# Kernel tuning notes

Hardware: AMD Instinct MI355X
Metric: run time of the kernel (lower is better)

Reference implementation:

```python
import math
import jax, jax.numpy as jnp
from jax import lax
import numpy as np

D_MODEL = 1024
BATCH = 16
SEQ = 4096
DEPTH = 2
DEC_BATCH = 1
DEC_SEQ = 16384

HEAD_DIM = 64
H_NA = 4
H_DIL = 6
H_GDN = 6
W_NA = H_NA * HEAD_DIM
W_DIL = H_DIL * HEAD_DIM
W_GDN = H_GDN * HEAD_DIM
GRID_W = 64
NA_KH = 8
NA_KW = 16
NA_QB = 16
NA_BAND = 32
DIL_PATTERN = ((128, 1), (512, 4), (2048, 16))
DIL_HPG = H_DIL // len(DIL_PATTERN)
BAND_Q = 64
ROPE_THETA = 10000.0
GDN_CHUNK = 64
CONV_K = 5
N_EXPERTS = 16
D_EXPERT = 2048
EC_FACTOR = 2
N_BRANCH = 3
D_IN = 3 * W_NA + 3 * W_DIL + 4 * W_GDN + 4 * H_GDN + N_BRANCH * D_MODEL
DN_ALPHA = (2 * DEPTH) ** 0.25
DN_BETA = (8 * DEPTH) ** -0.25
LN_EPS = 1e-5
NORM_EPS = 1e-6


def layer_norm(x, g, b):
    xf = x.astype(jnp.float32)
    mu = jnp.mean(xf, axis=-1, keepdims=True)
    var = jnp.mean(jnp.square(xf - mu), axis=-1, keepdims=True)
    return ((xf - mu) * lax.rsqrt(var + LN_EPS) * g + b).astype(x.dtype)


def rope(x, pos):
    half = x.shape[-1] // 2
    inv = ROPE_THETA ** (-jnp.arange(half, dtype=jnp.float32) / half)
    ang = pos.astype(jnp.float32)[:, None] * inv[None, :]
    cos, sin = jnp.cos(ang)[:, None, :], jnp.sin(ang)[:, None, :]
    x1, x2 = x[..., :half], x[..., half:]
    return jnp.concatenate([x1 * cos - x2 * sin, x1 * sin + x2 * cos], axis=-1)


def neighbourhood_attention(q, k, v, rpb):
    b, s, h, dh = q.shape
    rows = s // GRID_W
    kh = min(NA_KH, rows)
    n_cb = GRID_W // NA_QB
    r = jnp.arange(rows)
    row_idx = jnp.clip(r - kh // 2, 0, rows - kh)[:, None] + jnp.arange(kh)[None, :]
    band_start = jnp.clip(jnp.arange(n_cb) * NA_QB - (NA_BAND - NA_QB) // 2, 0, GRID_W - NA_BAND)
    col_idx = band_start[:, None] + jnp.arange(NA_BAND)[None, :]
    qc = jnp.arange(n_cb)[:, None] * NA_QB + jnp.arange(NA_QB)[None, :]
    win_start = jnp.clip(qc - NA_KW // 2, 0, GRID_W - NA_KW)
    kcol = col_idx[:, None, :]
    col_ok = (kcol >= win_start[:, :, None]) & (kcol < win_start[:, :, None] + NA_KW)
    dr = row_idx - r[:, None] + (NA_KH - 1)
    dc = jnp.clip(kcol - qc[:, :, None], -(NA_KW - 1), NA_KW - 1) + (NA_KW - 1)
    bias = rpb[:, dr[:, None, None, :, None], dc[None, :, :, None, :]]
    qg = q.astype(jnp.float32).reshape(b, rows, n_cb, NA_QB, h, dh) * dh ** -0.5
    kg = k.astype(jnp.float32).reshape(b, rows, GRID_W, h, dh)
    vg = v.astype(jnp.float32).reshape(b, rows, GRID_W, h, dh)
    gi_r, gi_c = row_idx[:, None, :, None], col_idx[None, :, None, :]
    kn = kg[:, gi_r, gi_c]
    vn = vg[:, gi_r, gi_c]
    sc = jnp.einsum('brjqhd,brjiwhd->bhrjqiw', qg, kn) + bias
    sc = jnp.where(col_ok[:, :, None, :], sc, -jnp.inf)
    p = jax.nn.softmax(sc, axis=(-2, -1))
    o = jnp.einsum('bhrjqiw,brjiwhd->brjqhd', p, vn)
    return o.reshape(b, s, h * dh)


def banded_attention(q, k, v, half):
    n, L, h, dh = q.shape
    qb = min(BAND_Q, L)
    nb = -(-L // qb)
    Lp = nb * qb
    width = qb + 2 * half
    qp = jnp.pad(q.astype(jnp.float32), ((0, 0), (0, Lp - L), (0, 0), (0, 0))).reshape(n, nb, qb, h, dh)
    pad_kv = ((0, 0), (half, Lp - L + half), (0, 0), (0, 0))
    kp = jnp.pad(k.astype(jnp.float32), pad_kv)
    vp = jnp.pad(v.astype(jnp.float32), pad_kv)
    starts = jnp.arange(nb) * qb
    kidx = starts[:, None] + jnp.arange(width)[None, :]
    kb = kp[:, kidx]
    vb = vp[:, kidx]
    qpos = starts[:, None] + jnp.arange(qb)[None, :]
    kpos = (kidx - half)[:, None, :]
    valid = (jnp.abs(qpos[:, :, None] - kpos) <= half) & (kpos >= 0) & (kpos < L)
    sc = jnp.einsum('nbqhd,nbkhd->nhbqk', qp, kb) * dh ** -0.5
    sc = jnp.where(valid, sc, -jnp.inf)
    m = jnp.max(sc, axis=-1, keepdims=True)
    p = jnp.exp(sc - m)
    den = jnp.sum(p, axis=-1)
    den_t = jnp.moveaxis(den, 1, -1)
    o = jnp.einsum('nhbqk,nbkhd->nbqhd', p, vb) / den_t[..., None]
    o = o.reshape(n, Lp, h, dh)[:, :L]
    m_t = jnp.moveaxis(m[..., 0], 1, -1).reshape(n, Lp, h)[:, :L]
    return o, m_t, den_t.reshape(n, Lp, h)[:, :L]


def dilated_attention(q, k, v):
    b, s, h, dh = q.shape
    outs, maxes, dens = [], [], []
    for g, (win, dil) in enumerate(DIL_PATTERN):
        lo, hi = g * DIL_HPG, (g + 1) * DIL_HPG
        half = win // (2 * dil)
        L = s // dil

        def to_classes(t):
            t = t[:, :, lo:hi].reshape(b, L, dil, DIL_HPG, dh)
            return jnp.swapaxes(t, 1, 2).reshape(b * dil, L, DIL_HPG, dh)

        def from_classes(t):
            rest = t.shape[2:]
            return jnp.swapaxes(t.reshape(b, dil, L, *rest), 1, 2).reshape(b, s, *rest)

        o, m, den = banded_attention(to_classes(q), to_classes(k), to_classes(v), half)
        outs.append(from_classes(o))
        maxes.append(from_classes(m))
        dens.append(from_classes(den))
    o = jnp.stack(outs)
    m = jnp.stack(maxes)
    den = jnp.stack(dens)
    wgt = den * jnp.exp(m - jnp.max(m, axis=0))
    o = jnp.sum(wgt[..., None] * o, axis=0) / jnp.sum(wgt, axis=0)[..., None]
    return o.reshape(b, s, DIL_HPG * dh)


def centred_depthwise_conv(x, w):
    c = x.shape[-1]
    return lax.conv_general_dilated(x, w[:, None, :].astype(x.dtype), window_strides=(1,),
                                    padding=[(CONV_K // 2, CONV_K // 2)],
                                    dimension_numbers=('NWC', 'WIO', 'NWC'), feature_group_count=c)


def l2_normalize(x):
    return x * lax.rsqrt(jnp.sum(jnp.square(x), axis=-1, keepdims=True) + NORM_EPS)


def gated_delta_chunked(q, k, v, beta, g):
    b, s, h, dk = q.shape
    c = GDN_CHUNK
    n = s // c

    def chunks(t):
        return jnp.moveaxis(t.reshape(b, n, c, h, -1), 3, 1)

    q = chunks(q) * dk ** -0.5
    k = chunks(k)
    v = chunks(v)
    beta = jnp.moveaxis(beta.reshape(b, n, c, h), 3, 1)
    gc = jnp.cumsum(jnp.moveaxis(g.reshape(b, n, c, h), 3, 1), axis=-1)
    incl = jnp.tril(jnp.ones((c, c), bool))
    strict = jnp.tril(jnp.ones((c, c), bool), -1)
    diff = gc[..., :, None] - gc[..., None, :]
    decay = jnp.where(incl, jnp.exp(jnp.where(incl, diff, 0.0)), 0.0)
    kb = k * beta[..., None]
    a_mat = jnp.where(strict, jnp.einsum('bhnid,bhnjd->bhnij', kb, k) * decay, 0.0)
    eye = jnp.eye(c, dtype=a_mat.dtype)
    t_mat = lax.linalg.triangular_solve(a_mat + eye, jnp.broadcast_to(eye, a_mat.shape),
                                        left_side=True, lower=True, unit_diagonal=True)
    w = jnp.einsum('bhnij,bhnjd->bhnid', t_mat, kb * jnp.exp(gc)[..., None])
    u = jnp.einsum('bhnij,bhnjd->bhnid', t_mat, v * beta[..., None])
    intra = jnp.where(incl, jnp.einsum('bhnid,bhnjd->bhnij', q, k) * decay, 0.0)
    q_dec = q * jnp.exp(gc)[..., None]
    k_dec = k * jnp.exp(gc[..., -1:] - gc)[..., None]
    g_last = jnp.exp(gc[..., -1])

    def step(state, inp):
        q_i, k_i, u_i, w_i, intra_i, gl_i = inp
        v_new = u_i - jnp.einsum('bhcd,bhde->bhce', w_i, state)
        o_i = jnp.einsum('bhcd,bhde->bhce', q_i, state) + jnp.einsum('bhij,bhje->bhie', intra_i, v_new)
        state = state * gl_i[..., None, None] + jnp.einsum('bhcd,bhce->bhde', k_i, v_new)
        return state, o_i

    xs = tuple(jnp.moveaxis(t, 2, 0) for t in (q_dec, k_dec, u, w, intra, g_last))
    state0 = jnp.zeros((b, h, dk, v.shape[-1]), q.dtype)
    _, o = lax.scan(step, state0, xs)
    o = jnp.moveaxis(jnp.moveaxis(o, 0, 2), 1, 3)
    return o.reshape(b, s, h, -1)


def gdn_branch(q, k, v, z, b_logit, a_logit, conv_w, a_log, dt_bias, norm_w):
    b, s, _ = q.shape
    qkv = jax.nn.silu(centred_depthwise_conv(jnp.concatenate([q, k, v], axis=-1), conv_w)).astype(jnp.float32)
    q, k, v = jnp.split(qkv, 3, axis=-1)
    q = l2_normalize(q.reshape(b, s, H_GDN, HEAD_DIM))
    k = l2_normalize(k.reshape(b, s, H_GDN, HEAD_DIM))
    v = v.reshape(b, s, H_GDN, HEAD_DIM)
    beta = jax.nn.sigmoid(b_logit.astype(jnp.float32)).reshape(b, s, 2, H_GDN)
    g = -jnp.exp(a_log) * jax.nn.softplus(a_logit.astype(jnp.float32).reshape(b, s, 2, H_GDN) + dt_bias)
    o_fwd = gated_delta_chunked(q, k, v, beta[:, :, 0], g[:, :, 0])
    rev = lambda t: jnp.flip(t, axis=1)
    o_bwd = rev(gated_delta_chunked(rev(q), rev(k), rev(v), rev(beta[:, :, 1]), rev(g[:, :, 1])))
    o = o_fwd + o_bwd
    o = o * lax.rsqrt(jnp.mean(jnp.square(o), axis=-1, keepdims=True) + NORM_EPS) * norm_w
    return o.reshape(b, s, W_GDN) * jax.nn.silu(z.astype(jnp.float32))


def token_mixer(x, w_in, na_rpb, conv_w, a_log, dt_bias, gdn_norm_w, w_br_na, w_br_dil, w_br_gdn, w_out):
    b, s, _ = x.shape
    proj = jnp.einsum('bsd,de->bse', x, w_in)
    sizes = (W_NA,) * 3 + (W_DIL,) * 3 + (W_GDN,) * 4 + (2 * H_GDN, 2 * H_GDN, N_BRANCH * D_MODEL)
    offsets = [int(o) for o in np.cumsum(sizes)[:-1]]
    qa, ka, va, qd, kd, vd, qc, kc, vc, zc, bc, ac, gates = jnp.split(proj, offsets, axis=-1)
    heads = lambda t, h: t.reshape(b, s, h, HEAD_DIM)
    o_na = neighbourhood_attention(heads(qa, H_NA), heads(ka, H_NA), heads(va, H_NA), na_rpb)
    pos = jnp.arange(s)
    o_dil = dilated_attention(rope(heads(qd, H_DIL).astype(jnp.float32), pos),
                              rope(heads(kd, H_DIL).astype(jnp.float32), pos), heads(vd, H_DIL))
    o_gdn = gdn_branch(qc, kc, vc, zc, bc, ac, conv_w, a_log, dt_bias, gdn_norm_w)
    gate = jax.nn.sigmoid(gates.astype(jnp.float32)).reshape(b, s, N_BRANCH, D_MODEL)
    br_na = jnp.einsum('bsw,wd->bsd', o_na.astype(x.dtype), w_br_na)
    br_dil = jnp.einsum('bsw,wd->bsd', o_dil.astype(x.dtype), w_br_dil)
    br_gdn = jnp.einsum('bsw,wd->bsd', o_gdn.astype(x.dtype), w_br_gdn)
    merged = gate[:, :, 0] * br_na + gate[:, :, 1] * br_dil + gate[:, :, 2] * br_gdn
    return jnp.einsum('bsd,de->bse', merged.astype(x.dtype), w_out)


def expert_choice_ffn(x, w_router, w_up, w_gate, w_down):
    b, s, d = x.shape
    n = b * s
    t = x.reshape(n, d)
# ... rest of the reference not shown
```

## Files before the change

kernel.hip:

```cpp
#include <hip/hip_runtime.h>
#include <stdint.h>
#include <stdio.h>

#define LAS __attribute__((address_space(3)))
#define DI __device__ __forceinline__
typedef unsigned short bf16_t;
typedef short bf16x8 __attribute__((ext_vector_type(8)));
typedef float f32x4 __attribute__((ext_vector_type(4)));
typedef float f32x2 __attribute__((ext_vector_type(2)));
typedef float f32x16 __attribute__((ext_vector_type(16)));
typedef unsigned u32x4 __attribute__((ext_vector_type(4)));
typedef unsigned u32x2 __attribute__((ext_vector_type(2)));
typedef __bf16 bf16x2v __attribute__((ext_vector_type(2)));

#ifndef MK_N_LAUNCHES
#define MK_N_LAUNCHES 1
#endif

constexpr int D = 1024, T_ALL = 81920, T_P = 65536, T_S = 16384, SLABMAX = 32768, NSLAB = 3;
constexpr int DIN = 6552, NPROJ = 6656;
constexpr int C_GATE = 0, C_QA = 3072, C_KA = 3328, C_VA = 3584, C_QD = 3840, C_KD = 4224, C_VD = 4608, C_QC = 4992, C_KC = 5376, C_VC = 5760, C_ZC = 6144;
constexpr int NE = 16, DE = 2048, CAP_P = 8192, CAP_S = 2048, CAP = CAP_P + CAP_S;
constexpr float ALPHA = 1.41421356237f, LN_EPS = 1e-5f, NORM_EPS = 1e-6f;
constexpr size_t MiB = 1u << 20;
constexpr size_t WS_CTL = 0, WS_WIN = 1 * MiB, WS_WBR = 14 * MiB, WS_WOUT = 16 * MiB, WS_WGU = 18 * MiB, WS_WD = 82 * MiB, WS_XB8 = 114 * MiB, WS_WG8 = 194 * MiB, WS_XB = 210 * MiB;
constexpr size_t WS_AFF = 370 * MiB, WS_SLOT = 375 * MiB, WS_IDX = 380 * MiB, WS_GATEV = 381 * MiB, WS_CS = 382 * MiB, WS_BIG = 386 * MiB, WS_END = 1130 * MiB;
constexpr size_t B_PROJ = 0, B_BA = 416 * MiB, B_ONA = 420 * MiB, B_ODIL = 436 * MiB, B_OGDN = 452 * MiB, B_DILP = 476 * MiB, B_DILM = 500 * MiB, B_GSCR = 502 * MiB, B_MERGEF = 502 * MiB, B_MERGED = 630 * MiB;
constexpr size_t B_XY0 = 0, B_XY1 = 160 * MiB, B_HID = 320 * MiB;
constexpr int GSTRIDE = 41216;
constexpr int LDS_BYTES = 147456;
constexpr int LDS_MISC = 145408;

DI unsigned pk2(float lo, float hi) { f32x2 v = {lo, hi}; bf16x2v b = __builtin_convertvector(v, bf16x2v); return __builtin_bit_cast(unsigned, b); }
DI unsigned pk4_fp8(float a, float b, float c, float d) {
    int w = __builtin_amdgcn_cvt_pk_fp8_f32(a, b, 0, false); w = __builtin_amdgcn_cvt_pk_fp8_f32(c, d, w, true); return (unsigned)w; }
DI float bflo(unsigned u) { return __uint_as_float(u << 16); }
DI float bfhi(unsigned u) { return __uint_as_float(u & 0xffff0000u); }
DI float frcp(float x) { return __builtin_amdgcn_rcpf(x); }
DI float frsq(float x) { return __builtin_amdgcn_rsqf(x); }
DI float sigmoidf_(float x) { return frcp(1.0f + __expf(-x)); }
DI float siluf_(float x) { return x * frcp(1.0f + __expf(-x)); }
DI float wave_sum(float v) {
#pragma unroll
    for (int o = 1; o < 64; o <<= 1) v += __shfl_xor(v, o);
    return v;
}
#define MFMA32(a, b, c) __builtin_amdgcn_mfma_f32_32x32x16_bf16((a), (b), (c), 0, 0, 0)
DI int crow(int reg, int h) { return (reg & 3) + 8 * (reg >> 2) + 4 * h; }
DI f32x16 zero16() { f32x16 z; for (int i = 0; i < 16; ++i) z[i] = 0.f; return z; }
template <int S> DI bf16x8 pack8(const f32x16& x) {
// ... 132 lines not shown
                    for (int n = 0; n < 2; ++n) acc[a][b][m][n] = (f32x4){0.f, 0.f, 0.f, 0.f};
        cur = nxt; cA = nA; cB = nB; ++ui;
    }
    PG8_WAIT_V(0);
    if (wr == 0) PG8_BAR;
    PG8_BAR;
#undef PG8_SA
#undef PG8_SB
#undef PG8_STAGE
#undef PG8_LDA
#undef PG8_LD8
#undef PG8_LDB
#undef PG8_MMA
#undef PG8_WAIT_V
#undef PG8_WAIT_L
#undef PG8_BAR
#undef PG8_SCHED
}

struct EpiInProj {
    static constexpr bool PERM = true, SEG = false, FP8 = false;
    bf16_t* O; float* BA;
    __device__ __forceinline__ void operator()(const f32x4 (&acc)[2][2][4][2], const Unit& u, int wr, int wc, int fr, int fq) const {
        const int row0 = u.pm * BM + wr * 64 + fr, col0 = 3072 + u.pn * BM + wc * 32 + 8 * fq;
        const bool sig = false, ba = (u.pn == 13) && (wc == 0) && (fq < 3);
#pragma unroll
        for (int ai = 0; ai < 2; ++ai)
#pragma unroll
            for (int m = 0; m < 4; ++m) { const int row = row0 + ai * HALF + m * 16; bf16_t* rowp = O + (size_t)row * NPROJ + col0;
#pragma unroll
                for (int bj = 0; bj < 2; ++bj) { f32x4 v0 = acc[ai][bj][m][0], v1 = acc[ai][bj][m][1];
                    if (sig) {
#pragma unroll
                        for (int j = 0; j < 4; ++j) { v0[j] = sigmoidf_(v0[j]); v1[j] = sigmoidf_(v1[j]); } }
                    u32x4 w; w.x = pk2(v0[0], v0[1]); w.y = pk2(v0[2], v0[3]); w.z = pk2(v1[0], v1[1]); w.w = pk2(v1[2], v1[3]);
                    *(u32x4*)(rowp + bj * HALF) = w;
                    if (bj == 1 && ba) { float* bp = BA + (size_t)row * 32 + 8 * fq; *(f32x4*)bp = v0; *(f32x4*)(bp + 4) = v1; } } }
    }
};
struct EpiGates {
    static constexpr bool PERM = true, SEG = false, FP8 = true;
    bf16_t* O;
    __device__ __forceinline__ void operator()(const f32x4 (&acc)[2][2][4][2], const Unit& u, int wr, int wc, int fr, int fq) const {
        const int row0 = u.pm * BM + wr * 64 + fr, col0 = u.pn * BM + wc * 32 + 8 * fq;
#pragma unroll
        for (int ai = 0; ai < 2; ++ai)
#pragma unroll
            for (int m = 0; m < 4; ++m) { int rowi = row0 + ai * HALF + m * 16; asm volatile("" : "+v"(rowi)); bf16_t* rowp = O + (size_t)rowi * NPROJ + col0;
#pragma unroll
                for (int bj = 0; bj < 2; ++bj) { f32x4 v0 = acc[ai][bj][m][0] * 0.03125f, v1 = acc[ai][bj][m][1] * 0.03125f;
#pragma unroll
                    for (int j = 0; j < 4; ++j) { v0[j] = sigmoidf_(v0[j]); v1[j] = sigmoidf_(v1[j]); }
                    u32x4 w; w.x = pk2(v0[0], v0[1]); w.y = pk2(v0[2], v0[3]); w.z = pk2(v1[0], v1[1]); w.w = pk2(v1[2], v1[3]);
                    *(u32x4*)(rowp + bj * HALF) = w; }
                asm volatile("" ::: "memory"); }
    }
};
struct EpiGateCat {
    static constexpr bool PERM = false, SEG = true, FP8 = false;
    const bf16_t* PROJ; bf16_t* MB;
    __device__ __forceinline__ void mid(f32x4 (&acc)[2][2][4][2], const Unit& u, int seg, int wr, int wc, int fr, int fq) const {
        const int row0 = u.pm * BM + wr * 64 + fr, col0 = u.pn * BM + wc * 32 + 4 * fq;
#pragma unroll
        for (int ai = 0; ai < 2; ++ai) {
            int rowb = row0 + ai * HALF; asm volatile("" : "+v"(rowb)); const bf16_t* gp0 = PROJ + (size_t)rowb * NPROJ + C_GATE + seg * 1024 + col0;
            u32x2 ga[4][2][2], gb[4][2][2];
#pragma unroll
            for (int m = 0; m < 4; ++m)
#pragma unroll
                for (int bj = 0; bj < 2; ++bj)
#pragma unroll
                    for (int n = 0; n < 2; ++n) { const bf16_t* gp = gp0 + (size_t)(m * 16) * NPROJ + bj * HALF + n * 16; ga[m][bj][n] = *(const u32x2*)gp; gb[m][bj][n] = *(const u32x2*)(gp + 1024); }
#pragma unroll
            for (int m = 0; m < 4; ++m)
#pragma unroll
                for (int bj = 0; bj < 2; ++bj)
#pragma unroll
                    for (int n = 0; n < 2; ++n) { const u32x2 a_ = ga[m][bj][n], b_ = gb[m][bj][n];
                        f32x4& v = acc[ai][bj][m][n]; v[0] *= bflo(a_.x) * frcp(bflo(b_.x)); v[1] *= bfhi(a_.x) * frcp(bfhi(b_.x)); v[2] *= bflo(a_.y) * frcp(bflo(b_.y)); v[3] *= bfhi(a_.y) * frcp(bfhi(b_.y)); }
            asm volatile("" ::: "memory"); }
    }
    __device__ __forceinline__ void operator()(const f32x4 (&acc)[2][2][4][2], const Unit& u, int wr, int wc, int fr, int fq) const {
        const int row0 = u.pm * BM + wr * 64 + fr, col0 = u.pn * BM + wc * 32 + 4 * fq;
#pragma unroll
        for (int ai = 0; ai < 2; ++ai) {
            int rowb = row0 + ai * HALF; asm volatile("" : "+v"(rowb)); const bf16_t* gp0 = PROJ + (size_t)rowb * NPROJ + C_GATE + 2 * 1024 + col0; bf16_t* mp0 = MB + (size_t)rowb * D + col0;
            u32x2 gw[4][2][2];
#pragma unroll
            for (int m = 0; m < 4; ++m)
#pragma unroll
                for (int bj = 0; bj < 2; ++bj)
#pragma unroll
                    for (int n = 0; n < 2; ++n) gw[m][bj][n] = *(const u32x2*)(gp0 + (size_t)(m * 16) * NPROJ + bj * HALF + n * 16);
#pragma unroll
            for (int m = 0; m < 4; ++m)
#pragma unroll
                for (int bj = 0; bj < 2; ++bj)
#pragma unroll
                    for (int n = 0; n < 2; ++n) { const u32x2 g_ = gw[m][bj][n]; const f32x4 v = acc[ai][bj][m][n];
                        u32x2 w; w.x = pk2(v[0] * bflo(g_.x), v[1] * bfhi(g_.x)); w.y = pk2(v[2] * bflo(g_.y), v[3] * bfhi(g_.y)); *(u32x2*)(mp0 + (size_t)(m * 16) * D + bj * HALF + n * 16) = w; }
            asm volatile("" ::: "memory"); }
    }
};
struct EpiRes {
    static constexpr bool PERM = true, SEG = false, FP8 = false;
    const bf16_t* XR; bf16_t* H;
    __device__ __forceinline__ void operator()(const f32x4 (&acc)[2][2][4][2], const Unit& u, int wr, int wc, int fr, int fq) const {
        const int row0 = u.pm * BM + wr * 64 + fr, col0 = u.pn * BM + wc * 32 + 8 * fq;
#pragma unroll
        for (int ai = 0; ai < 2; ++ai) {
            int rowb = row0 + ai * HALF; asm volatile("" : "+v"(rowb)); const size_t off0 = (size_t)rowb * D + col0;
            u32x4 xr[4][2];
#pragma unroll
            for (int m = 0; m < 4; ++m)
#pragma unroll
                for (int bj = 0; bj < 2; ++bj) xr[m][bj] = *(const u32x4*)(XR + off0 + (size_t)(m * 16) * D + bj * HALF);
#pragma unroll
            for (int m = 0; m < 4; ++m)
#pragma unroll
                for (int bj = 0; bj < 2; ++bj) { const u32x4 x = xr[m][bj]; const f32x4 v0 = acc[ai][bj][m][0], v1 = acc[ai][bj][m][1]; u32x4 w;
                    w.x = pk2(bflo(x.x) * ALPHA + v0[0], bfhi(x.x) * ALPHA + v0[1]); w.y = pk2(bflo(x.y) * ALPHA + v0[2], bfhi(x.y) * ALPHA + v0[3]);
                    w.z = pk2(bflo(x.z) * ALPHA + v1[0], bfhi(x.z) * ALPHA + v1[1]); w.w = pk2(bflo(x.w) * ALPHA + v1[2], bfhi(x.w) * ALPHA + v1[3]);
                    *(u32x4*)(H + off0 + (size_t)(m * 16) * D + bj * HALF) = w; }
// ... 335 lines not shown
#pragma unroll
        for (int j = 0; j < 8; ++j) { const int d = 8 * p + j; P0[d * TLD + (i ^ tsw(d))] = (bf16_t)(pk2(k[h2][j] * ekd, 0.f) & 0xffffu); } }
    __syncthreads();
    { const int hh = lane >> 5, rr = lane & 31;
        if (wg == 0) {
#pragma unroll
            for (int t4 = 0; t4 < 4; ++t4) { const int mtb = t4 >> 1, nta = t4 & 1; const f32x16 a = mm_tile<true, true>(WT, P0, 32 * mtb, 32 * nta, lane);
                f32x16 na; for (int r = 0; r < 16; ++r) na[r] = -a[r];
                *(bf16x8*)(G + (size_t)((nta * 4 + 2 * mtb) * 64 + lane) * 16) = pack8<0>(na); *(bf16x8*)(G + (size_t)((nta * 4 + 2 * mtb + 1) * 64 + lane) * 16) = pack8<1>(na); }
        } else if (wg == 1) {
#pragma unroll
            for (int t4 = 0; t4 < 4; ++t4) { const int mta = t4 >> 1, nte = t4 & 1; const f32x16 a = mm_tile<true, true>(P0, UT, 32 * mta, 32 * nte, lane);
                bf16x8* dp = (bf16x8*)(G + 8192 + (size_t)((nte * 2 + mta) * 64 + lane) * 32); dp[0] = pack8<0>(a); dp[1] = pack8<1>(a); }
        } else if (wg == 2) {
#pragma unroll
            for (int t4 = 0; t4 < 4; ++t4) { const int mtb = t4 >> 1, nti = t4 & 1; const f32x16 a = mm_tile<true, false>(WT, INTRA, 32 * mtb, 32 * nti, lane);
                f32x16 qe; const LAS bf16_t* qd = P1 + (32 * nti + rr) * TLD + 32 * mtb + 4 * hh;
#pragma unroll
                for (int g = 0; g < 4; ++g) { const u32x2 w = *(const LAS u32x2*)(qd + 8 * g); qe[4 * g] = bflo(w.x) - a[4 * g]; qe[4 * g + 1] = bfhi(w.x) - a[4 * g + 1]; qe[4 * g + 2] = bflo(w.y) - a[4 * g + 2]; qe[4 * g + 3] = bfhi(w.y) - a[4 * g + 3]; }
                *(bf16x8*)(G + 16384 + (size_t)((nti * 4 + 2 * mtb) * 64 + lane) * 16) = pack8<0>(qe); *(bf16x8*)(G + 16384 + (size_t)((nti * 4 + 2 * mtb + 1) * 64 + lane) * 16) = pack8<1>(qe); }
        } else {
#pragma unroll
            for (int t4 = 0; t4 < 4; ++t4) { const int mti = t4 >> 1, nte = t4 & 1; const f32x16 a = mm_tile<false, true>(INTRA, UT, 32 * mti, 32 * nte, lane);
                bf16_t* dst = (bf16_t*)(G + 24576) + (size_t)(32 * nte + rr) * 64 + 32 * mti + 4 * hh;
#pragma unroll
                for (int g = 0; g < 4; ++g) { u32x2 w; w.x = pk2(a[4 * g], a[4 * g + 1]); w.y = pk2(a[4 * g + 2], a[4 * g + 3]); *(u32x2*)(dst + 8 * g) = w; } }
            if (lane == 0) *(float*)(G + 40960) = __expf(gcl);
        } }
    __syncthreads();
}

DI void pv_accum(const f32x16 (&acc)[2][2], f32x16 (&o)[2][2], const LAS bf16_t* Vt, int lane) {
    const int r = lane & 31, hh = lane >> 5;
#pragma unroll
    for (int mt = 0; mt < 2; ++mt) {
        {   const bf16x8 p0 = pack8<0>(acc[mt][0]), p1 = pack8<0>(acc[mt][1]);
#pragma unroll
            for (int mo = 0; mo < 2; ++mo) { const LAS bf16_t* s = Vt + (32 * mo + r) * TLD; const int c0 = (32 * mt + 4 * hh) ^ tsw(32 * mo + r);
                const u32x2 lo = *(const LAS u32x2*)(s + c0), hi = *(const LAS u32x2*)(s + (c0 ^ 8)); u32x4 w; w.x = lo.x; w.y = lo.y; w.z = hi.x; w.w = hi.y; const bf16x8 vf = __builtin_bit_cast(bf16x8, w);
                o[mo][0] = MFMA32(vf, p0, o[mo][0]); o[mo][1] = MFMA32(vf, p1, o[mo][1]); } }
        {   const bf16x8 p0 = pack8<1>(acc[mt][0]), p1 = pack8<1>(acc[mt][1]);
#pragma unroll
            for (int mo = 0; mo < 2; ++mo) { const LAS bf16_t* s = Vt + (32 * mo + r) * TLD; const int c0 = (32 * mt + 16 + 4 * hh) ^ tsw(32 * mo + r);
                const u32x2 lo = *(const LAS u32x2*)(s + c0), hi = *(const LAS u32x2*)(s + (c0 ^ 8)); u32x4 w; w.x = lo.x; w.y = lo.y; w.z = hi.x; w.w = hi.y; const bf16x8 vf = __builtin_bit_cast(bf16x8, w);
                o[mo][0] = MFMA32(vf, p0, o[mo][0]); o[mo][1] = MFMA32(vf, p1, o[mo][1]); } }
    }
}
template <class F> DI void stage_vt(LAS bf16_t* Vt, int lane, F vrow) {
#pragma unroll
// ... 235 lines not shown
                for (int j = 0; j < 8; ++j) num[j] = 0.f;
#pragma unroll
                for (int g = 0; g < 3; ++g) { const float f = __expf(m[g] - M); den += f * dn[g]; const u32x4 a = *(const u32x4*)(DP + (((size_t)g * SLABMAX + tok) * 2 + hd) * 64 + 8 * p);
                    num[0] += f * bflo(a[0]); num[1] += f * bfhi(a[0]); num[2] += f * bflo(a[1]); num[3] += f * bfhi(a[1]); num[4] += f * bflo(a[2]); num[5] += f * bfhi(a[2]); num[6] += f * bflo(a[3]); num[7] += f * bfhi(a[3]); }
                const float inv = frcp(den);
                w.x = pk2(num[0] * inv, num[1] * inv); w.y = pk2(num[2] * inv, num[3] * inv); w.z = pk2(num[4] * inv, num[5] * inv); w.w = pk2(num[6] * inv, num[7] * inv); }
            if (part < 16) *(u32x4*)(OD + (size_t)tok * 768 + 8 * part) = w; } }
}

DI void phase_gdn_out(KArgs args, LAS unsigned char* L, const Ctx& c) {
    dil_merge(c);
    const int lane = c.lane, wave = c.wave, tid = c.tid, l = c.layer;
    const bf16_t* PROJ = BIGP(bf16_t, B_PROJ); unsigned char* GS = BIGP(unsigned char, B_GSCR); bf16_t* OG = BIGP(bf16_t, B_ONA) + 384;
    LAS float* OF = (LAS float*)L;
    for (int u = c.bid; u < (c.stok >> 6) * 6; u += c.G) { const int gch = u / 6, head = u % 6;
        { const int dir = wave >> 2, mt = (wave >> 1) & 1, nt = wave & 1, rr = lane & 31, hh = lane >> 5;
            const unsigned char* G = GS + (size_t)((gch * 6 + head) * 2 + dir) * GSTRIDE;
            const bf16_t* Qe = (const bf16_t*)(G + 16384); const bf16_t* Oct = (const bf16_t*)(G + 24576); const bf16_t* St = (const bf16_t*)(G + 32768);
            f32x16 acc = zero16();
#pragma unroll
            for (int ks = 0; ks < 4; ++ks) { const bf16x8 a = *(const bf16x8*)(Qe + (size_t)((mt * 4 + ks) * 64 + lane) * 8);
                const bf16x8 bw = *((const bf16x8*)St + (nt * 4 + ks) * 64 + lane); acc = MFMA32(a, bw, acc); }
            const int e = 32 * nt + rr;
#pragma unroll
            for (int g = 0; g < 4; ++g) { const u32x2 w = *(const u32x2*)(Oct + e * 64 + 32 * mt + 8 * g + 4 * hh);
                const float v0 = acc[4 * g] + bflo(w.x), v1 = acc[4 * g + 1] + bfhi(w.x), v2 = acc[4 * g + 2] + bflo(w.y), v3 = acc[4 * g + 3] + bfhi(w.y);
                const int i0 = 32 * mt + 8 * g + 4 * hh;
#pragma unroll
                for (int j = 0; j < 4; ++j) { const int ii = i0 + j, tl = dir ? 63 - ii : ii; OF[(dir * 64 + tl) * 68 + e] = (j == 0) ? v0 : (j == 1) ? v1 : (j == 2) ? v2 : v3; } } }
        __syncthreads();
        { const int i = tid >> 3, p = tid & 7; const size_t tok = (size_t)gch * 64 + i;
            const LAS float* a = OF + i * 68 + 8 * p; const LAS float* b = OF + (64 + i) * 68 + 8 * p;
            float ov[8]; float ss = 0.f;
#pragma unroll
            for (int j = 0; j < 8; ++j) { ov[j] = a[j] + b[j]; ss += ov[j] * ov[j]; }
            ss += __shfl_xor(ss, 1); ss += __shfl_xor(ss, 2); ss += __shfl_xor(ss, 4);
            const float rs = frsq(ss * (1.0f / 64.0f) + NORM_EPS);
            const u32x4 zw = *(const u32x4*)(PROJ + tok * NPROJ + C_ZC + 64 * head + 8 * p);
            const float* nw = args->in[7] + l * 64 + 8 * p;
            float r[8];
#pragma unroll
            for (int j = 0; j < 4; ++j) { r[2 * j] = ov[2 * j] * rs * nw[2 * j] * siluf_(bflo(zw[j])); r[2 * j + 1] = ov[2 * j + 1] * rs * nw[2 * j + 1] * siluf_(bfhi(zw[j])); }
            u32x4 w; w.x = pk2(r[0], r[1]); w.y = pk2(r[2], r[3]); w.z = pk2(r[4], r[5]); w.w = pk2(r[6], r[7]);
            *(u32x4*)(OG + tok * 768 + 64 * head + 8 * p) = w; }
        __syncthreads();
    }
}

// ... 89 lines not shown
DI int block_excl_scan(int v, LAS int* tmp, int tid, int& total) {
    const int lane = tid & 63, wave = tid >> 6; int x = v;
#pragma unroll
    for (int o = 1; o < 64; o <<= 1) { const int y = __shfl_up(x, o); if (lane >= o) x += y; }
    __syncthreads();
    if (lane == 63) tmp[wave] = x;
    __syncthreads();
    int base = 0, tot = 0;
#pragma unroll
    for (int w = 0; w < 8; ++w) { const int tw = tmp[w]; if (w < wave) base += tw; tot += tw; }
    total = tot;
    return base + x - v;
}
DI void phase_select(KArgs args, LAS unsigned char* L, const Ctx& c, int inst) {
    if (inst < 0 || inst >= 32) return;
    const int tid = c.tid, grp = inst >> 4, e = inst & 15;
    const int n = grp ? T_S : T_P, t0 = grp ? T_P : 0, C = n >> 3, slot0 = grp ? CAP_P : 0;
    const unsigned* v = (const unsigned*)(WSP(float, WS_AFF) + (size_t)e * T_ALL + t0);
    LAS unsigned* hist = (LAS unsigned*)L; LAS int* sh = (LAS int*)(L + 8192); LAS int* tmp = (LAS int*)(L + 8192 + 64);
    unsigned prefix = 0u; int kk = C;
    for (int pass = 0; pass < 3; ++pass) {
        const int shift = pass == 0 ? 21 : (pass == 1 ? 10 : 0); const unsigned bmask = pass == 2 ? 1023u : 2047u;
        const unsigned mhi = pass == 0 ? 0u : (pass == 1 ? 0xFFE00000u : 0xFFFFFC00u);
        *(LAS u32x4*)(hist + 4 * tid) = (u32x4){0u, 0u, 0u, 0u};
        __syncthreads();
        for (int i = tid * 4; i < n; i += 512 * 16) {
            u32x4 x4[4];
#pragma unroll
            for (int k = 0; k < 4; ++k) x4[k] = *(const u32x4*)(v + i + k * 2048);
#pragma unroll
            for (int k = 0; k < 4; ++k)
#pragma unroll
                for (int j = 0; j < 4; ++j) { const unsigned x = x4[k][j]; if ((x & mhi) == prefix) __hip_atomic_fetch_add(&hist[(x >> shift) & bmask], 1u, __ATOMIC_RELAXED, __HIP_MEMORY_SCOPE_WORKGROUP); } }
        __syncthreads();
        {
            const u32x4 hv = *(const LAS u32x4*)(hist + 2044 - 4 * tid); int tot;
            int cum = block_excl_scan((int)(hv[0] + hv[1] + hv[2] + hv[3]), tmp, tid, tot);
            const int c1 = cum + (int)hv.w, c2 = c1 + (int)hv.z, c3 = c2 + (int)hv.y, c4 = c3 + (int)hv.x;
            if (cum < kk && kk <= c4) { const int j = kk <= c1 ? 0 : (kk <= c2 ? 1 : (kk <= c3 ? 2 : 3)); const int cb = kk <= c1 ? cum : (kk <= c2 ? c1 : (kk <= c3 ? c2 : c3));
                sh[0] = 2047 - 4 * tid - j; sh[1] = kk - cb; } }
        __syncthreads();
        prefix |= ((unsigned)sh[0]) << shift; kk = sh[1];
        __syncthreads();
    }
    const unsigned thr = prefix;
    const int per = n >> 9, i0 = tid * per;
    int ngt = 0, ntie = 0;
// ... 41 lines not shown
    __syncthreads();
    XcdBarrier bar; bar.bar = (unsigned*)(c.ws + WS_CTL) + 1024; bar.x = 0; bar.st = MISC;
    if (hi - lo > 1) bar = xcd_barrier_post((unsigned*)(c.ws + WS_CTL) + 1024, MISC);
    int pc = 0;
#ifndef PHMASK
#define PHMASK 0xFFFF
#endif
#define PHON(k) (((PHMASK) >> (k)) & 1)
#ifndef REPMASK
#define REPMASK 0x0
#endif
#define PH_BEGIN(k) if (PHON(k) && pc >= lo && pc < hi) { { int tz = threadIdx.x; asm volatile("" : "+v"(tz)); c.tid = tz; c.lane = tz & 63; c.wave = __builtin_amdgcn_readfirstlane(tz >> 6); } KArgs ka = kargs(); c.ws = ka->ws; c.out = ka->out; { int b_ = blockIdx.x, g_ = gridDim.x; asm volatile("" : "+s"(b_), "+s"(g_)); c.bid = b_; c.G = g_; } for (int rep_ = 0; rep_ < (((REPMASK) >> (k)) & 1) + 1; ++rep_) { if (rep_) __syncthreads(); c.dry = (rep_ + 1 < (((REPMASK) >> (k)) & 1) + 1);
#ifndef BARREP
#define BARREP 0
#endif
#define PH_END   } if (pc + 1 < hi) { xcd_barrier(bar); if (BARREP) { xcd_barrier(bar); xcd_barrier(bar); } } else { asm volatile("s_waitcnt vmcnt(0)" ::: "memory"); __syncthreads(); } } ++pc;

    for (int layer = 0; layer < 2; ++layer) {
        c.layer = layer;
        PH_BEGIN(0) phase_weights(ka, L, c); PH_END
        for (int slab = 0; slab < NSLAB; ++slab) {
            c.slab = slab; c.nseq = slab < 2 ? 8 : 1; c.seqlen = slab < 2 ? 4096 : 16384; c.stok = slab < 2 ? 32768 : 16384; c.sbase = slab * 32768; const int stok = c.stok; const size_t sbase = (size_t)c.sbase;
            PH_BEGIN(1) {
                { pg8::Gemm g{WSP(bf16_t, WS_XB) + sbase * D, WSP(bf16_t, WS_WIN), stok, 3584, D}; pg8::StaticOrder S; S.init(stok, 3584, c.G, c.bid);
                  pg8::EpiInProj E{BIGP(bf16_t, B_PROJ), BIGP(float, B_BA)};
                  pg8::gemm_phase<pg8::EpiInProj, pg8::StaticOrder>(L, g, S, E); }
                { pg8::Gemm g{(const bf16_t*)(WSP(unsigned char, WS_XB8) + sbase * D), (const bf16_t*)WSP(unsigned char, WS_WG8), stok, 3072, D / 2}; pg8::StaticOrder S; S.init(stok, 3072, c.G, c.bid);
                  pg8::EpiGates E{BIGP(bf16_t, B_PROJ)};
                  pg8::gemm_phase<pg8::EpiGates, pg8::StaticOrder>(L, g, S, E); } } PH_END
            PH_BEGIN(2) phase_mix_a(ka, L, c); PH_END
            PH_BEGIN(3) phase_scan(ka, L, c); PH_END
            PH_BEGIN(4) phase_gdn_out(ka, L, c); PH_END
            PH_BEGIN(5) {
                pg8::StaticOrder S; S.init(stok, D, c.G, c.bid);
                pg8::Gemm g{BIGP(bf16_t, B_ONA), WSP(bf16_t, WS_WBR), stok, D, 768}; pg8::EpiGateCat E{BIGP(bf16_t, B_PROJ), BIGP(bf16_t, B_MERGED)};
                pg8::gemm_phase<pg8::EpiGateCat, pg8::StaticOrder>(L, g, S, E); } PH_END
            PH_BEGIN(6) {
                pg8::Gemm g{BIGP(bf16_t, B_MERGED), WSP(bf16_t, WS_WOUT), stok, D, D}; pg8::StaticOrder S; S.init(stok, D, c.G, c.bid);
                pg8::EpiRes E{WSP(bf16_t, WS_XB) + sbase * D, (bf16_t*)c.out + sbase * D};
                pg8::gemm_phase<pg8::EpiRes, pg8::StaticOrder>(L, g, S, E); } PH_END
#ifndef LN1PROBE
#define LN1PROBE 0
#endif
            PH_BEGIN(7) if (LN1PROBE) { c.dry = 1; phase_ln1(ka, L, c); __syncthreads(); c.dry = 0; } phase_ln1(ka, L, c); PH_END
        }
        PH_BEGIN(8) phase_select(ka, L, c, c.bid < 16 ? 16 + c.bid : -1); PH_END
        PH_BEGIN(9) phase_gather(ka, L, c); PH_END
        for (int half = 0; half < 2; ++half) {
            PH_BEGIN(10) {
                pg8::Gemm g{BIGP(bf16_t, half ? B_XY1 : B_XY0), (const bf16_t*)(WSP(unsigned char, WS_WGU) + (size_t)half * 8 * 4096 * D), 8 * CAP, 8 * 4096, D / 2}; pg8::MoeOrder S; S.init(8, CAP / 256, 16, c.G, c.bid);
                pg8::EpiSwiglu E{BIGP(unsigned char, B_HID)};
                pg8::gemm_phase<pg8::EpiSwiglu, pg8::MoeOrder>(L, g, S, E); } PH_END
            PH_BEGIN(11) {
                pg8::Gemm g{BIGP(bf16_t, B_HID), (const bf16_t*)(WSP(unsigned char, WS_WD) + (size_t)half * 8 * D * DE), 8 * CAP, 8 * D, DE / 2}; pg8::MoeOrder S; S.init(8, CAP / 256, 4, c.G, c.bid);
                pg8::EpiDown E{BIGP(bf16_t, half ? B_XY1 : B_XY0), WSP(float, WS_GATEV) + (size_t)half * 8 * CAP};
                pg8::gemm_phase<pg8::EpiDown, pg8::MoeOrder>(L, g, S, E); } PH_END
        }
        PH_BEGIN(12) phase_ln2(ka, L, c); PH_END
// ... 31 lines not shown
```

Baseline: 9.202 ms.

## Store sigmoid gates in a tile-blocked buffer and stagger the two input GEMMs

Gate sigmoids move out of the wide projection buffer into a separate buffer laid out per GEMM tile and lane. The gate-merge epilogue then reads them with contiguous 16-byte loads that match its own tile, and switches to a permuted layout. The projection row stride shrinks from 6656 to 3584 columns. Half the blocks now run the gate GEMM before the input projection, spreading memory traffic more evenly, and the GDN intra-chunk scratch is stored as packed 8-wide fragments. The change adds layout coupling between the two epilogues and tile indexing that assumes fixed tile counts.

Result: faster. 8.921 ms (-3.1%).

```diff
diff --git a/kernel.hip b/kernel.hip
--- a/kernel.hip
+++ b/kernel.hip
@@ -18,14 +18,14 @@
 #endif
 
 constexpr int D = 1024, T_ALL = 81920, T_P = 65536, T_S = 16384, SLABMAX = 32768, NSLAB = 3;
-constexpr int DIN = 6552, NPROJ = 6656;
-constexpr int C_GATE = 0, C_QA = 3072, C_KA = 3328, C_VA = 3584, C_QD = 3840, C_KD = 4224, C_VD = 4608, C_QC = 4992, C_KC = 5376, C_VC = 5760, C_ZC = 6144;
+constexpr int DIN = 6552, NPROJ = 3584;
+constexpr int C_QA = 0, C_KA = 256, C_VA = 512, C_QD = 768, C_KD = 1152, C_VD = 1536, C_QC = 1920, C_KC = 2304, C_VC = 2688, C_ZC = 3072;
 constexpr int NE = 16, DE = 2048, CAP_P = 8192, CAP_S = 2048, CAP = CAP_P + CAP_S;
 constexpr float ALPHA = 1.41421356237f, LN_EPS = 1e-5f, NORM_EPS = 1e-6f;
 constexpr size_t MiB = 1u << 20;
 constexpr size_t WS_CTL = 0, WS_WIN = 1 * MiB, WS_WBR = 14 * MiB, WS_WOUT = 16 * MiB, WS_WGU = 18 * MiB, WS_WD = 82 * MiB, WS_XB8 = 114 * MiB, WS_WG8 = 194 * MiB, WS_XB = 210 * MiB;
 constexpr size_t WS_AFF = 370 * MiB, WS_SLOT = 375 * MiB, WS_IDX = 380 * MiB, WS_GATEV = 381 * MiB, WS_CS = 382 * MiB, WS_BIG = 386 * MiB, WS_END = 1130 * MiB;
-constexpr size_t B_PROJ = 0, B_BA = 416 * MiB, B_ONA = 420 * MiB, B_ODIL = 436 * MiB, B_OGDN = 452 * MiB, B_DILP = 476 * MiB, B_DILM = 500 * MiB, B_GSCR = 502 * MiB, B_MERGEF = 502 * MiB, B_MERGED = 630 * MiB;
+constexpr size_t B_PROJ = 0, B_GATES = 224 * MiB, B_BA = 416 * MiB, B_ONA = 420 * MiB, B_ODIL = 436 * MiB, B_OGDN = 452 * MiB, B_DILP = 476 * MiB, B_DILM = 500 * MiB, B_GSCR = 502 * MiB, B_MERGEF = 502 * MiB, B_MERGED = 630 * MiB;
 constexpr size_t B_XY0 = 0, B_XY1 = 160 * MiB, B_HID = 320 * MiB;
 constexpr int GSTRIDE = 41216;
 constexpr int LDS_BYTES = 147456;
@@ -204,12 +204,12 @@
     static constexpr bool PERM = true, SEG = false, FP8 = false;
     bf16_t* O; float* BA;
     __device__ __forceinline__ void operator()(const f32x4 (&acc)[2][2][4][2], const Unit& u, int wr, int wc, int fr, int fq) const {
-        const int row0 = u.pm * BM + wr * 64 + fr, col0 = 3072 + u.pn * BM + wc * 32 + 8 * fq;
+        const int row0 = u.pm * BM + wr * 64 + fr, col0 = u.pn * BM + wc * 32 + 8 * fq;
         const bool sig = false, ba = (u.pn == 13) && (wc == 0) && (fq < 3);
 #pragma unroll
         for (int ai = 0; ai < 2; ++ai)
 #pragma unroll
-            for (int m = 0; m < 4; ++m) { const int row = row0 + ai * HALF + m * 16; bf16_t* rowp = O + (size_t)row * NPROJ + col0;
+            for (int m = 0; m < 4; ++m) { int row = row0 + ai * HALF + m * 16; asm volatile("" : "+v"(row)); bf16_t* rowp = O + (size_t)row * NPROJ + col0;
 #pragma unroll
                 for (int bj = 0; bj < 2; ++bj) { f32x4 v0 = acc[ai][bj][m][0], v1 = acc[ai][bj][m][1];
                     if (sig) {
@@ -222,65 +222,61 @@
 };
 struct EpiGates {
     static constexpr bool PERM = true, SEG = false, FP8 = true;
-    bf16_t* O;
+    u32x4* G;
+    __device__ __forceinline__ void operator()(const f32x4 (&acc)[2][2][4][2], const Unit& u, int wr, int wc, int fr, int fq) const {
+#pragma unroll
+        for (int ai = 0; ai < 2; ++ai)
+#pragma unroll
+            for (int m = 0; m < 4; ++m) {
+                unsigned boff = (unsigned)(((u.pm * 12 + u.pn) * (16 * 512) + ((wr * 4 + wc) * 64 + fq * 16 + fr)) * 16 + ((ai * 4 + m) * 2) * 8192); asm volatile("" : "+v"(boff));
+#pragma unroll
+                for (int bj = 0; bj < 2; ++bj) { f32x4 v0 = acc[ai][bj][m][0] * 0.03125f, v1 = acc[ai][bj][m][1] * 0.03125f;
+#pragma unroll
+                    for (int j = 0; j < 4; ++j) { v0[j] = sigmoidf_(v0[j]); v1[j] = sigmoidf_(v1[j]); }
+                    u32x4 w; w.x = pk2(v0[0], v0[1]); w.y = pk2(v0[2], v0[3]); w.z = pk2(v1[0], v1[1]); w.w = pk2(v1[2], v1[3]);
+                    *(u32x4*)((unsigned char*)G + (boff + bj * 8192)) = w; }
+                asm volatile("" ::: "memory"); }
+    }
+};
+struct EpiGateCat {
+    static constexpr bool PERM = true, SEG = true, FP8 = false;
+    const u32x4* GT; bf16_t* MB;
+    __device__ __forceinline__ void mid(f32x4 (&acc)[2][2][4][2], const Unit& u, int seg, int wr, int wc, int fr, int fq) const {
+#pragma unroll
+        for (int ai = 0; ai < 2; ++ai) {
+            int toff = (wr * 4 + wc) * 64 + fq * 16 + fr; asm volatile("" : "+v"(toff));
+            const u32x4* ga = GT + ((size_t)u.pm * 12 + seg * 4 + u.pn) * (16 * 512) + toff; const u32x4* gb = ga + (size_t)4 * 16 * 512;
+            u32x4 A_[4][2], B_[4][2];
+#pragma unroll
+            for (int m = 0; m < 4; ++m)
+#pragma unroll
+                for (int bj = 0; bj < 2; ++bj) { A_[m][bj] = ga[((ai * 4 + m) * 2 + bj) * 512]; B_[m][bj] = gb[((ai * 4 + m) * 2 + bj) * 512]; }
+#pragma unroll
+            for (int m = 0; m < 4; ++m)
+#pragma unroll
+                for (int bj = 0; bj < 2; ++bj) { const u32x4 a_ = A_[m][bj], b_ = B_[m][bj]; f32x4& v0 = acc[ai][bj][m][0]; f32x4& v1 = acc[ai][bj][m][1];
+                    v0[0] *= bflo(a_.x) * frcp(bflo(b_.x)); v0[1] *= bfhi(a_.x) * frcp(bfhi(b_.x)); v0[2] *= bflo(a_.y) * frcp(bflo(b_.y)); v0[3] *= bfhi(a_.y) * frcp(bfhi(b_.y));
+                    v1[0] *= bflo(a_.z) * frcp(bflo(b_.z)); v1[1] *= bfhi(a_.z) * frcp(bfhi(b_.z)); v1[2] *= bflo(a_.w) * frcp(bflo(b_.w)); v1[3] *= bfhi(a_.w) * frcp(bfhi(b_.w)); }
+            asm volatile("" ::: "memory"); }
+    }
     __device__ __forceinline__ void operator()(const f32x4 (&acc)[2][2][4][2], const Unit& u, int wr, int wc, int fr, int fq) const {
         const int row0 = u.pm * BM + wr * 64 + fr, col0 = u.pn * BM + wc * 32 + 8 * fq;
 #pragma unroll
-        for (int ai = 0; ai < 2; ++ai)
-#pragma unroll
-            for (int m = 0; m < 4; ++m) { int rowi = row0 + ai * HALF + m * 16; asm volatile("" : "+v"(rowi)); bf16_t* rowp = O + (size_t)rowi * NPROJ + col0;
-#pragma unroll
-                for (int bj = 0; bj < 2; ++bj) { f32x4 v0 = acc[ai][bj][m][0] * 0.03125f, v1 = acc[ai][bj][m][1] * 0.03125f;
-#pragma unroll
-                    for (int j = 0; j < 4; ++j) { v0[j] = sigmoidf_(v0[j]); v1[j] = sigmoidf_(v1[j]); }
-                    u32x4 w; w.x = pk2(v0[0], v0[1]); w.y = pk2(v0[2], v0[3]); w.z = pk2(v1[0], v1[1]); w.w = pk2(v1[2], v1[3]);
-                    *(u32x4*)(rowp + bj * HALF) = w; }
-                asm volatile("" ::: "memory"); }
-    }
-};
-struct EpiGateCat {
-    static constexpr bool PERM = false, SEG = true, FP8 = false;
-    const bf16_t* PROJ; bf16_t* MB;
-    __device__ __forceinline__ void mid(f32x4 (&acc)[2][2][4][2], const Unit& u, int seg, int wr, int wc, int fr, int fq) const {
-        const int row0 = u.pm * BM + wr * 64 + fr, col0 = u.pn * BM + wc * 32 + 4 * fq;
-#pragma unroll
         for (int ai = 0; ai < 2; ++ai) {
-            int rowb = row0 + ai * HALF; asm volatile("" : "+v"(rowb)); const bf16_t* gp0 = PROJ + (size_t)rowb * NPROJ + C_GATE + seg * 1024 + col0;
-            u32x2 ga[4][2][2], gb[4][2][2];
+            int rowb = row0 + ai * HALF; asm volatile("" : "+v"(rowb)); bf16_t* mp0 = MB + (size_t)rowb * D + col0;
+            int toff = (wr * 4 + wc) * 64 + fq * 16 + fr; asm volatile("" : "+v"(toff));
+            const u32x4* gc = GT + ((size_t)u.pm * 12 + 8 + u.pn) * (16 * 512) + toff;
+            u32x4 gw[4][2];
 #pragma unroll
             for (int m = 0; m < 4; ++m)
 #pragma unroll
-                for (int bj = 0; bj < 2; ++bj)
-#pragma unroll
-                    for (int n = 0; n < 2; ++n) { const bf16_t* gp = gp0 + (size_t)(m * 16) * NPROJ + bj * HALF + n * 16; ga[m][bj][n] = *(const u32x2*)gp; gb[m][bj][n] = *(const u32x2*)(gp + 1024); }
+                for (int bj = 0; bj < 2; ++bj) gw[m][bj] = gc[((ai * 4 + m) * 2 + bj) * 512];
 #pragma unroll
             for (int m = 0; m < 4; ++m)
 #pragma unroll
-                for (int bj = 0; bj < 2; ++bj)
-#pragma unroll
-                    for (int n = 0; n < 2; ++n) { const u32x2 a_ = ga[m][bj][n], b_ = gb[m][bj][n];
-                        f32x4& v = acc[ai][bj][m][n]; v[0] *= bflo(a_.x) * frcp(bflo(b_.x)); v[1] *= bfhi(a_.x) * frcp(bfhi(b_.x)); v[2] *= bflo(a_.y) * frcp(bflo(b_.y)); v[3] *= bfhi(a_.y) * frcp(bfhi(b_.y)); }
-            asm volatile("" ::: "memory"); }
-    }
-    __device__ __forceinline__ void operator()(const f32x4 (&acc)[2][2][4][2], const Unit& u, int wr, int wc, int fr, int fq) const {
-        const int row0 = u.pm * BM + wr * 64 + fr, col0 = u.pn * BM + wc * 32 + 4 * fq;
-#pragma unroll
-        for (int ai = 0; ai < 2; ++ai) {
-            int rowb = row0 + ai * HALF; asm volatile("" : "+v"(rowb)); const bf16_t* gp0 = PROJ + (size_t)rowb * NPROJ + C_GATE + 2 * 1024 + col0; bf16_t* mp0 = MB + (size_t)rowb * D + col0;
-            u32x2 gw[4][2][2];
-#pragma unroll
-            for (int m = 0; m < 4; ++m)
-#pragma unroll
-                for (int bj = 0; bj < 2; ++bj)
-#pragma unroll
-                    for (int n = 0; n < 2; ++n) gw[m][bj][n] = *(const u32x2*)(gp0 + (size_t)(m * 16) * NPROJ + bj * HALF + n * 16);
-#pragma unroll
-            for (int m = 0; m < 4; ++m)
-#pragma unroll
-                for (int bj = 0; bj < 2; ++bj)
-#pragma unroll
-                    for (int n = 0; n < 2; ++n) { const u32x2 g_ = gw[m][bj][n]; const f32x4 v = acc[ai][bj][m][n];
-                        u32x2 w; w.x = pk2(v[0] * bflo(g_.x), v[1] * bfhi(g_.x)); w.y = pk2(v[2] * bflo(g_.y), v[3] * bfhi(g_.y)); *(u32x2*)(mp0 + (size_t)(m * 16) * D + bj * HALF + n * 16) = w; }
+                for (int bj = 0; bj < 2; ++bj) { const u32x4 g_ = gw[m][bj]; const f32x4 v0 = acc[ai][bj][m][0], v1 = acc[ai][bj][m][1]; u32x4 w;
+                    w.x = pk2(v0[0] * bflo(g_.x), v0[1] * bfhi(g_.x)); w.y = pk2(v0[2] * bflo(g_.y), v0[3] * bfhi(g_.y)); w.z = pk2(v1[0] * bflo(g_.z), v1[1] * bfhi(g_.z)); w.w = pk2(v1[2] * bflo(g_.w), v1[3] * bfhi(g_.w));
+                    *(u32x4*)(mp0 + (size_t)(m * 16) * D + bj * HALF) = w; }
             asm volatile("" ::: "memory"); }
     }
 };
@@ -662,9 +658,7 @@
         } else {
 #pragma unroll
             for (int t4 = 0; t4 < 4; ++t4) { const int mti = t4 >> 1, nte = t4 & 1; const f32x16 a = mm_tile<false, true>(INTRA, UT, 32 * mti, 32 * nte, lane);
-                bf16_t* dst = (bf16_t*)(G + 24576) + (size_t)(32 * nte + rr) * 64 + 32 * mti + 4 * hh;
-#pragma unroll
-                for (int g = 0; g < 4; ++g) { u32x2 w; w.x = pk2(a[4 * g], a[4 * g + 1]); w.y = pk2(a[4 * g + 2], a[4 * g + 3]); *(u32x2*)(dst + 8 * g) = w; } }
+                bf16x8* dp = (bf16x8*)(G + 24576) + (size_t)((nte * 2 + mti) * 2) * 64 + lane; dp[0] = pack8<0>(a); dp[64] = pack8<1>(a); }
             if (lane == 0) *(float*)(G + 40960) = __expf(gcl);
         } }
     __syncthreads();
@@ -946,8 +940,9 @@
             for (int ks = 0; ks < 4; ++ks) { const bf16x8 a = *(const bf16x8*)(Qe + (size_t)((mt * 4 + ks) * 64 + lane) * 8);
                 const bf16x8 bw = *((const bf16x8*)St + (nt * 4 + ks) * 64 + lane); acc = MFMA32(a, bw, acc); }
             const int e = 32 * nt + rr;
-#pragma unroll
-            for (int g = 0; g < 4; ++g) { const u32x2 w = *(const u32x2*)(Oct + e * 64 + 32 * mt + 8 * g + 4 * hh);
+            const u32x4 oc0 = *((const u32x4*)Oct + ((nt * 2 + mt) * 2) * 64 + lane), oc1 = *((const u32x4*)Oct + ((nt * 2 + mt) * 2 + 1) * 64 + lane);
+#pragma unroll
+            for (int g = 0; g < 4; ++g) { u32x2 w; w.x = (g == 0) ? oc0.x : (g == 1) ? oc0.z : (g == 2) ? oc1.x : oc1.z; w.y = (g == 0) ? oc0.y : (g == 1) ? oc0.w : (g == 2) ? oc1.y : oc1.w;
                 const float v0 = acc[4 * g] + bflo(w.x), v1 = acc[4 * g + 1] + bfhi(w.x), v2 = acc[4 * g + 2] + bflo(w.y), v3 = acc[4 * g + 3] + bfhi(w.y);
                 const int i0 = 32 * mt + 8 * g + 4 * hh;
 #pragma unroll
@@ -1083,7 +1078,7 @@
     for (int pass = 0; pass < 3; ++pass) {
         const int shift = pass == 0 ? 21 : (pass == 1 ? 10 : 0); const unsigned bmask = pass == 2 ? 1023u : 2047u;
         const unsigned mhi = pass == 0 ? 0u : (pass == 1 ? 0xFFE00000u : 0xFFFFFC00u);
-        *(LAS u32x4*)(hist + 4 * tid) = (u32x4){0u, 0u, 0u, 0u};
+        { unsigned zz; asm volatile("v_mov_b32 %0, 0" : "=v"(zz)); u32x4 z4; z4.x = zz; z4.y = zz; z4.z = zz; z4.w = zz; *(LAS u32x4*)(hist + 4 * tid) = z4; }
         __syncthreads();
         for (int i = tid * 4; i < n; i += 512 * 16) {
             u32x4 x4[4];
@@ -1171,18 +1166,20 @@
         for (int slab = 0; slab < NSLAB; ++slab) {
             c.slab = slab; c.nseq = slab < 2 ? 8 : 1; c.seqlen = slab < 2 ? 4096 : 16384; c.stok = slab < 2 ? 32768 : 16384; c.sbase = slab * 32768; const int stok = c.stok; const size_t sbase = (size_t)c.sbase;
             PH_BEGIN(1) {
-                { pg8::Gemm g{WSP(bf16_t, WS_XB) + sbase * D, WSP(bf16_t, WS_WIN), stok, 3584, D}; pg8::StaticOrder S; S.init(stok, 3584, c.G, c.bid);
-                  pg8::EpiInProj E{BIGP(bf16_t, B_PROJ), BIGP(float, B_BA)};
-                  pg8::gemm_phase<pg8::EpiInProj, pg8::StaticOrder>(L, g, S, E); }
-                { pg8::Gemm g{(const bf16_t*)(WSP(unsigned char, WS_XB8) + sbase * D), (const bf16_t*)WSP(unsigned char, WS_WG8), stok, 3072, D / 2}; pg8::StaticOrder S; S.init(stok, 3072, c.G, c.bid);
-                  pg8::EpiGates E{BIGP(bf16_t, B_PROJ)};
-                  pg8::gemm_phase<pg8::EpiGates, pg8::StaticOrder>(L, g, S, E); } } PH_END
+                const int swp = (c.bid >> 2) & 1;
+                for (int k2 = 0; k2 < 2; ++k2) {
+                  if ((k2 ^ swp) == 0) { pg8::Gemm g{WSP(bf16_t, WS_XB) + sbase * D, WSP(bf16_t, WS_WIN), stok, 3584, D}; pg8::StaticOrder S; S.init(stok, 3584, c.G, c.bid);
+                    pg8::EpiInProj E{BIGP(bf16_t, B_PROJ), BIGP(float, B_BA)};
+                    pg8::gemm_phase<pg8::EpiInProj, pg8::StaticOrder>(L, g, S, E); }
+                  else { pg8::Gemm g{(const bf16_t*)(WSP(unsigned char, WS_XB8) + sbase * D), (const bf16_t*)WSP(unsigned char, WS_WG8), stok, 3072, D / 2}; pg8::StaticOrder S; S.init(stok, 3072, c.G, c.bid);
+                    pg8::EpiGates E{BIGP(u32x4, B_GATES)};
+                    pg8::gemm_phase<pg8::EpiGates, pg8::StaticOrder>(L, g, S, E); } } } PH_END
             PH_BEGIN(2) phase_mix_a(ka, L, c); PH_END
             PH_BEGIN(3) phase_scan(ka, L, c); PH_END
             PH_BEGIN(4) phase_gdn_out(ka, L, c); PH_END
             PH_BEGIN(5) {
                 pg8::StaticOrder S; S.init(stok, D, c.G, c.bid);
-                pg8::Gemm g{BIGP(bf16_t, B_ONA), WSP(bf16_t, WS_WBR), stok, D, 768}; pg8::EpiGateCat E{BIGP(bf16_t, B_PROJ), BIGP(bf16_t, B_MERGED)};
+                pg8::Gemm g{BIGP(bf16_t, B_ONA), WSP(bf16_t, WS_WBR), stok, D, 768}; pg8::EpiGateCat E{BIGP(u32x4, B_GATES), BIGP(bf16_t, B_MERGED)};
                 pg8::gemm_phase<pg8::EpiGateCat, pg8::StaticOrder>(L, g, S, E); } PH_END
             PH_BEGIN(6) {
                 pg8::Gemm g{BIGP(bf16_t, B_MERGED), WSP(bf16_t, WS_WOUT), stok, D, D}; pg8::StaticOrder S; S.init(stok, D, c.G, c.bid);
```
